# Performance work log

Hardware: AMD Instinct MI355X
Metric: run time of the kernel (lower is better)

The kernel has to match this reference:

```python
"""One layer of a hybrid bidirectional encoder trunk applied to two request groups that share the same weights.

Inputs:  x_prompt (BATCH, SEQ, D_MODEL), x_sample (DEC_BATCH, DEC_SEQ, D_MODEL),
         p_prompt (DEPTH, BATCH, SEQ, 256), p_sample (DEPTH, DEC_BATCH, DEC_SEQ, 256), weights.
Outputs: (y_prompt (BATCH, SEQ, D_MODEL), y_sample (DEC_BATCH, DEC_SEQ, D_MODEL)).

Layer: h = RMSNorm(x); z = h @ W_in (single combined projection, columns split between
the RWKV-7 branch, the 2-D neighbourhood-attention branch and the two merge gates);
branch outputs are projected to D_MODEL, merged by per-channel sigmoid gates, passed
through one output projection and added to x; then RMSNorm + SwiGLU FFN residual; then
the gated per-layer input embedding is added. A final RMSNorm closes the trunk.
"""
import jax, jax.numpy as jnp
from jax import lax
import numpy as np

D_MODEL = 1024
BATCH = 1
SEQ = 16384
DEPTH = 1
DEC_BATCH = 16
DEC_SEQ = 2048

HEAD_DIM = 64
RWKV_WIDTH = D_MODEL // 2
RWKV_HEADS = RWKV_WIDTH // HEAD_DIM
NA_WIDTH = D_MODEL // 2
NA_HEADS = NA_WIDTH // HEAD_DIM
DECAY_LORA = 64
AAA_LORA = 64
GATE_LORA = 128
GRID_W = 64
NA_ROWS = 8
NA_COLS = 16
D_FF = -(-8 * D_MODEL // (3 * 256)) * 256
PLE_DIM = 256
NORM_EPS = 1e-6
GN_EPS = 64e-5
RWKV_SIZES = (RWKV_WIDTH, RWKV_WIDTH, RWKV_WIDTH, DECAY_LORA, DECAY_LORA, AAA_LORA, AAA_LORA, GATE_LORA)
RWKV_SPLITS = tuple(int(s) for s in np.cumsum(RWKV_SIZES)[:-1])
RWKV_IN = sum(RWKV_SIZES)
NA_IN = 3 * NA_WIDTH
GATE_IN = 2 * D_MODEL
D_IN = RWKV_IN + NA_IN + GATE_IN


def rmsnorm(x, g):
    xf = x.astype(jnp.float32)
    y = xf * lax.rsqrt(jnp.mean(xf * xf, axis=-1, keepdims=True) + NORM_EPS)
    return (y * g.astype(jnp.float32)).astype(x.dtype)


def centred_shift(z, mu_prev, mu_next):
    zp = jnp.pad(z[:, :-1], ((0, 0), (1, 0), (0, 0)))
    zn = jnp.pad(z[:, 1:], ((0, 0), (0, 1), (0, 0)))
    return z + mu_prev * (zp - z) + mu_next * (zn - z)


def wkv7_scan(r, w, k, v, a, b, reverse):
    """Directional RWKV-7 recurrence. Inputs (B, T, H, N) float32; returns (B, T, H, N).
    State S (B, H, N_v, N_k): S <- S diag(w) + (S a) b^T + v k^T ; y = S r.
    Forward reads the state including token t, backward reads it before adding t."""
    B, T, H, N = r.shape
    xs = tuple(jnp.moveaxis(t, 1, 0) for t in (r, w, k, v, a, b))

    def step(S, inp):
        r_t, w_t, k_t, v_t, a_t, b_t = inp
        S_new = (S * w_t[:, :, None, :]
                 + jnp.einsum('bhvk,bhk->bhv', S, a_t)[..., None] * b_t[:, :, None, :]
                 + v_t[..., None] * k_t[:, :, None, :])
        y = jnp.einsum('bhvk,bhk->bhv', S if reverse else S_new, r_t)
        return S_new, y

    S0 = jnp.zeros((B, H, N, N), jnp.float32)
    _, ys = lax.scan(step, S0, xs, reverse=reverse)
    return jnp.moveaxis(ys, 0, 1)


def rwkv7_branch(z, L):
    """z: (B, T, RWKV_IN) projected columns -> (B, T, RWKV_WIDTH)."""
    B, T, _ = z.shape
    f32 = jnp.float32
    z = centred_shift(z, L['mu_prev'], L['mu_next'])
    r, k, v, wd_f, wd_b, ad_f, ad_b, gd = jnp.split(z, RWKV_SPLITS, axis=-1)
    r, k, v = r.astype(f32), k.astype(f32), v.astype(f32)

    def decay(wd, w0, w2):
        w = -jax.nn.softplus(-(w0.astype(f32) + (jnp.tanh(wd) @ w2).astype(f32))) - 0.5
        return jnp.exp(-jnp.exp(w))

    def rate(ad, a0, a2):
        return jax.nn.sigmoid(a0.astype(f32) + (ad @ a2).astype(f32))

    w_f = decay(wd_f, L['w0_f'], L['w2_f'])
    w_b = decay(wd_b, L['w0_b'], L['w2_b'])
    a_f = rate(ad_f, L['a0_f'], L['a2_f'])
    a_b = rate(ad_b, L['a0_b'], L['a2_b'])
    g = (jax.nn.sigmoid(gd) @ L['g2']).astype(f32)
    k_a = L['k_a'].astype(f32)
    k_f = k * (1.0 + (a_f - 1.0) * k_a)
    k_b = k * (1.0 + (a_b - 1.0) * k_a)

    hd = lambda t: t.reshape(B, T, RWKV_HEADS, HEAD_DIM)
    kk = hd(k * L['k_k'].astype(f32))
    kk = kk / jnp.maximum(jnp.sqrt(jnp.sum(kk * kk, axis=-1, keepdims=True)), 1e-12)
    rh, vh = hd(r), hd(v)
    o = (wkv7_scan(rh, hd(w_f), hd(k_f), vh, -kk, kk * hd(a_f), False)
         + wkv7_scan(rh, hd(w_b), hd(k_b), vh, -kk, kk * hd(a_b), True))
    mu = jnp.mean(o, axis=-1, keepdims=True)
    var = jnp.mean(jnp.square(o - mu), axis=-1, keepdims=True)
    o = (o - mu) * lax.rsqrt(var + GN_EPS)
    o = o.reshape(B, T, RWKV_WIDTH) * L['lnx_w'].astype(f32) + L['lnx_b'].astype(f32)
    bonus = jnp.sum(rh * hd(0.5 * (k_f + k_b)) * L['r_k'].astype(f32), axis=-1, keepdims=True) * vh
    o = o + bonus.reshape(B, T, RWKV_WIDTH)
    return (o * g).astype(z.dtype)


def neighbourhood_attention(q, k, v, rpb):
    """q, k, v: (B, T, NA_WIDTH); rpb: (NA_HEADS, 2*NA_ROWS-1, 2*NA_COLS-1).
    Each token at grid (row, col) attends to the kh x NA_COLS window of neighbours,
    clamped inside the grid. Returns (B, T, NA_WIDTH)."""
    B, T, _ = q.shape
    rows = T // GRID_W
    kh = min(NA_ROWS, rows)
    shp = (B, rows, GRID_W, NA_HEADS, HEAD_DIM)
    q, k, v = q.reshape(shp), k.reshape(shp), v.reshape(shp)
    row_start = jnp.clip(jnp.arange(rows) - kh // 2, 0, rows - kh)
    cols = jnp.arange(GRID_W)
    col_idx = (jnp.clip(cols - NA_COLS // 2, 0, GRID_W - NA_COLS)[:, None]
               + jnp.arange(NA_COLS)[None, :])
    dc_idx = col_idx - cols[:, None] + (NA_COLS - 1)
    col_bias = rpb.astype(jnp.float32)[:, :, dc_idx]
    scale = HEAD_DIM ** -0.5

    def row_block(r):
        rs = row_start[r]
        kr = lax.dynamic_slice_in_dim(k, rs, kh, axis=1)[:, :, col_idx]
        vr = lax.dynamic_slice_in_dim(v, rs, kh, axis=1)[:, :, col_idx]
        qr = lax.dynamic_index_in_dim(q, r, axis=1, keepdims=False)
        s = jnp.einsum('bwhd,biwjhd->bhwij', qr, kr).astype(jnp.float32) * scale
        dr = rs + jnp.arange(kh) - r + (NA_ROWS - 1)
        bias = jnp.take(col_bias, dr, axis=1)
        s = s + jnp.transpose(bias, (0, 2, 1, 3))[None]
        p = jax.nn.softmax(s.reshape(B, NA_HEADS, GRID_W, kh * NA_COLS), axis=-1)
        p = p.reshape(s.shape).astype(v.dtype)
        return jnp.einsum('bhwij,biwjhd->bwhd', p, vr)

    out = lax.map(row_block, jnp.arange(rows))
    return jnp.moveaxis(out, 0, 1).reshape(B, T, NA_WIDTH)


def encoder_layer(x, p, L):
    h = rmsnorm(x, L['g_mix'])
    z = h @ L['w_in']
    z_rwkv = z[..., :RWKV_IN]
    z_na = z[..., RWKV_IN:RWKV_IN + NA_IN]
    z_gate = z[..., RWKV_IN + NA_IN:]
    u_a = rwkv7_branch(z_rwkv, L)
    q, k, v = jnp.split(z_na, 3, axis=-1)
    u_n = neighbourhood_attention(q, k, v, L['rpb'])
    gate_a, gate_n = jnp.split(jax.nn.sigmoid(z_gate), 2, axis=-1)
    m = gate_a * (u_a @ L['w_br_a']) + gate_n * (u_n @ L['w_br_n'])
    x = x + m @ L['w_out']
    h = rmsnorm(x, L['g_ffn'])
    x = x + (jax.nn.silu(h @ L['w_gate']) * (h @ L['w_up'])) @ L['w_down']
    x = x + (p @ L['w_ple']) * jax.nn.sigmoid(rmsnorm(x, L['g_ple']) @ L['w_pg'])
    return x


def trunk(x, p, layers, g_final):
    for i in range(DEPTH):
        L = {name: arr[i] for name, arr in layers.items()}
        x = encoder_layer(x, p[i], L)
    return rmsnorm(x, g_final)


def setup_inputs(seed: int = 0) -> dict:
    key = jax.random.key(seed)
    ks = iter(jax.random.split(key, 40))

    def nrm(shape, scale):
        return scale * jax.random.normal(next(ks), shape, jnp.float32)

    def gain(shape):
        return 1.0 + nrm(shape, 0.02)

    def unif(shape, lo, hi):
        return jax.random.uniform(next(ks), shape, jnp.float32, lo, hi)

    return {
        'x_prompt': nrm((BATCH, SEQ, D_MODEL), 1.0),
        'x_sample': nrm((DEC_BATCH, DEC_SEQ, D_MODEL), 1.0),
        'p_prompt': nrm((DEPTH, BATCH, SEQ, PLE_DIM), 1.0),
        'p_sample': nrm((DEPTH, DEC_BATCH, DEC_SEQ, PLE_DIM), 1.0),
        'g_mix': gain((DEPTH, D_MODEL)),
        'w_in': nrm((DEPTH, D_MODEL, D_IN), D_MODEL ** -0.5),
        'mu_prev': unif((DEPTH, RWKV_IN), 0.0, 0.5),
        'mu_next': unif((DEPTH, RWKV_IN), 0.0, 0.5),
        'w0_f': unif((DEPTH, RWKV_WIDTH), -5.0, -1.0),
        'w2_f': nrm((DEPTH, DECAY_LORA, RWKV_WIDTH), 0.3 * DECAY_LORA ** -0.5),
        'w0_b': unif((DEPTH, RWKV_WIDTH), -5.0, -1.0),
        'w2_b': nrm((DEPTH, DECAY_LORA, RWKV_WIDTH), 0.3 * DECAY_LORA ** -0.5),
        'a0_f': nrm((DEPTH, RWKV_WIDTH), 0.1),
        'a2_f': nrm((DEPTH, AAA_LORA, RWKV_WIDTH), 0.5 * AAA_LORA ** -0.5),
        'a0_b': nrm((DEPTH, RWKV_WIDTH), 0.1),
        'a2_b': nrm((DEPTH, AAA_LORA, RWKV_WIDTH), 0.5 * AAA_LORA ** -0.5),
        'g2': nrm((DEPTH, GATE_LORA, RWKV_WIDTH), GATE_LORA ** -0.5),
        'k_k': 0.85 + nrm((DEPTH, RWKV_WIDTH), 0.02),
        'k_a': gain((DEPTH, RWKV_WIDTH)),
        'r_k': nrm((DEPTH, RWKV_HEADS, HEAD_DIM), 0.1),
        'lnx_w': gain((DEPTH, RWKV_WIDTH)),
        'lnx_b': nrm((DEPTH, RWKV_WIDTH), 0.01),
        'rpb': nrm((DEPTH, NA_HEADS, 2 * NA_ROWS - 1, 2 * NA_COLS - 1), 0.1),
        'w_br_a': nrm((DEPTH, RWKV_WIDTH, D_MODEL), RWKV_WIDTH ** -0.5),
        'w_br_n': nrm((DEPTH, NA_WIDTH, D_MODEL), NA_WIDTH ** -0.5),
        'w_out': nrm((DEPTH, D_MODEL, D_MODEL), D_MODEL ** -0.5),
        'g_ffn': gain((DEPTH, D_MODEL)),
        'w_gate': nrm((DEPTH, D_MODEL, D_FF), D_MODEL ** -0.5),
        'w_up': nrm((DEPTH, D_MODEL, D_FF), D_MODEL ** -0.5),
        'w_down': nrm((DEPTH, D_FF, D_MODEL), D_FF ** -0.5),
        'g_ple': gain((DEPTH, D_MODEL)),
        'w_ple': nrm((DEPTH, PLE_DIM, D_MODEL), PLE_DIM ** -0.5),
        'w_pg': nrm((DEPTH, D_MODEL, D_MODEL), D_MODEL ** -0.5),
        'g_final': gain((D_MODEL,)),
    }


def reference(x_prompt, x_sample, p_prompt, p_sample, g_mix, w_in, mu_prev, mu_next,
              w0_f, w2_f, w0_b, w2_b, a0_f, a2_f, a0_b, a2_b, g2, k_k, k_a, r_k,
              lnx_w, lnx_b, rpb, w_br_a, w_br_n, w_out, g_ffn, w_gate, w_up, w_down,
              g_ple, w_ple, w_pg, g_final):
    layers = {
        'g_mix': g_mix, 'w_in': w_in, 'mu_prev': mu_prev, 'mu_next': mu_next,
        'w0_f': w0_f, 'w2_f': w2_f, 'w0_b': w0_b, 'w2_b': w2_b,
        'a0_f': a0_f, 'a2_f': a2_f, 'a0_b': a0_b, 'a2_b': a2_b,
        'g2': g2, 'k_k': k_k, 'k_a': k_a, 'r_k': r_k, 'lnx_w': lnx_w, 'lnx_b': lnx_b,
        'rpb': rpb, 'w_br_a': w_br_a, 'w_br_n': w_br_n, 'w_out': w_out,
        'g_ffn': g_ffn, 'w_gate': w_gate, 'w_up': w_up, 'w_down': w_down,
        'g_ple': g_ple, 'w_ple': w_ple, 'w_pg': w_pg,
    }
    y_prompt = trunk(x_prompt, p_prompt, layers, g_final)
    y_sample = trunk(x_sample, p_sample, layers, g_final)
    return (y_prompt, y_sample)
```

## Files before the change

kernel.hip:

```cpp
#include <hip/hip_runtime.h>
#include <hip/hip_cooperative_groups.h>
#include <cstdio>
#include <cstdint>
namespace cg = cooperative_groups;

#ifndef SKIP_SCAN
#define SKIP_SCAN 0
#endif
#ifndef SKIP_NA
#define SKIP_NA 0
#endif
#ifndef REP_SCAN
#define REP_SCAN 0
#endif
#ifndef REP_MISC
#define REP_MISC 0
#endif
#ifndef REP_NA
#define REP_NA 0
#endif
#ifndef REP_SYNC
#define REP_SYNC 0
#endif
#ifndef KSTAGGER
#define KSTAGGER 1
#endif
#ifndef REP_GEMM
#define REP_GEMM 0
#endif
#ifndef MK_MULTI
#define MK_MULTI 0
#endif

#define DEV __device__ __forceinline__
#define VT ((int)(threadIdx.x & 255))
#define VB ((int)(blockIdx.x * 2 + (threadIdx.x >> 8)))
#define VG ((int)(gridDim.x * 2))

typedef unsigned short bf16_t;
typedef short bf16x8 __attribute__((ext_vector_type(8)));
typedef short bf16x4 __attribute__((ext_vector_type(4)));
typedef float f32x4 __attribute__((ext_vector_type(4)));
typedef float f32x2 __attribute__((ext_vector_type(2)));
typedef unsigned u32x4 __attribute__((ext_vector_type(4)));
typedef unsigned u32x2 __attribute__((ext_vector_type(2)));

constexpr int NT = 49152, NTP = 16384, DM = 1024, ZW = 3456, DFF = 2816;
constexpr int CH = 256, NCHUNK = NT / CH, NSUB = CH / 16;
constexpr int NPH = 13;

constexpr size_t OFF_WIN_T = 4096;
constexpr size_t OFF_WBRA_T = OFF_WIN_T + (size_t)5504 * 1024 * 2;
constexpr size_t OFF_WBRN_T = OFF_WBRA_T + (size_t)1024 * 512 * 2;
constexpr size_t OFF_WOUT_T = OFF_WBRN_T + (size_t)1024 * 512 * 2;
constexpr size_t OFF_WGATE_T = OFF_WOUT_T + (size_t)1024 * 1024 * 2;
constexpr size_t OFF_WUP_T = OFF_WGATE_T + (size_t)2816 * 1024 * 2;
constexpr size_t OFF_WDOWN_T = OFF_WUP_T + (size_t)2816 * 1024 * 2;
constexpr size_t OFF_WPLE_T = OFF_WDOWN_T + (size_t)2816 * 1024 * 2;
constexpr size_t OFF_WPG_T = OFF_WPLE_T + (size_t)1024 * 256 * 2;
constexpr size_t OFF_HMIX = OFF_WPG_T + (size_t)1024 * 1024 * 2;
constexpr size_t OFF_Z = OFF_HMIX + (size_t)NT * 1024 * 2;
constexpr size_t OFF_UA = OFF_Z + (size_t)NT * ZW * 2;
constexpr size_t OFF_LORA = OFF_UA + (size_t)NT * 512 * 2;
constexpr size_t WS_END1 = OFF_LORA + 196608 * 2;
constexpr size_t OFF_RSS = WS_END1;
constexpr size_t WS_END3 = OFF_RSS + (size_t)NT * 4 * 4;
constexpr size_t OFF_X1 = OFF_HMIX;
constexpr size_t OFF_ACT = OFF_X1 + (size_t)NT * 1024 * 4;
constexpr size_t WS_END2 = OFF_ACT + (size_t)NT * DFF * 2;
static_assert(WS_END1 <= 536870912ull && WS_END2 <= 536870912ull && WS_END3 <= 536870912ull, "workspace");
constexpr size_t OUT_PBF = (size_t)NT * 1024 * 2;

constexpr int LDS_BYTES = 131072;

struct Params {
    const float* in[34];
    float* out;
    unsigned char* ws;
    int ph_lo, ph_hi;
};

typedef __bf16 bf16x2n __attribute__((ext_vector_type(2)));
DEV unsigned pk2(float lo, float hi) { const f32x2 v = {lo, hi}; return __builtin_bit_cast(unsigned, __builtin_convertvector(v, bf16x2n)); }
DEV float bf_lo(unsigned u) { return __uint_as_float(u << 16); }
DEV float bf_hi(unsigned u) { return __uint_as_float(u & 0xffff0000u); }
DEV f32x4 ld4bf(const bf16_t* p) { u32x2 u = *(const u32x2*)p; return (f32x4){bf_lo(u.x), bf_hi(u.x), bf_lo(u.y), bf_hi(u.y)}; }
DEV void st4bf(bf16_t* p, f32x4 v) { u32x2 u; u.x = pk2(v[0], v[1]); u.y = pk2(v[2], v[3]); *(u32x2*)p = u; }
DEV float wave_sum(float v) {
#pragma unroll
    for (int o = 32; o > 0; o >>= 1) v += __shfl_xor(v, o);
    return v;
}
DEV float dpp_x1(float v) { return __int_as_float(__builtin_amdgcn_update_dpp(0, __float_as_int(v), 0xB1, 0xF, 0xF, true)); }
DEV float dpp_x2(float v) { return __int_as_float(__builtin_amdgcn_update_dpp(0, __float_as_int(v), 0x4E, 0xF, 0xF, true)); }
DEV float dpp_hm(float v) { return __int_as_float(__builtin_amdgcn_update_dpp(0, __float_as_int(v), 0x141, 0xF, 0xF, true)); }
DEV float dpp_rm(float v) { return __int_as_float(__builtin_amdgcn_update_dpp(0, __float_as_int(v), 0x140, 0xF, 0xF, true)); }
DEV float sum16(float v) { v += dpp_x1(v); v += dpp_x2(v); v += dpp_hm(v); v += dpp_rm(v); return v; }
DEV float sigmoidf_(float x) { return __builtin_amdgcn_rcpf(1.f + __expf(-x)); }
DEV const float* xrow(const Params& p, int t) { return t < NTP ? p.in[0] + (size_t)t * DM : p.in[1] + (size_t)(t - NTP) * DM; }
DEV const float* prow(const Params& p, int t) { return t < NTP ? p.in[2] + (size_t)t * 256 : p.in[3] + (size_t)(t - NTP) * 256; }

template <int rmode = 0>
DEV void transpose_tile(const float* __restrict__ W, int K, int N, bf16_t* __restrict__ Wt, int tile, float* lds) {
    const int ntn = N / 64, kb = tile / ntn, nb = tile % ntn, k0 = kb * 64, n0 = nb * 64, tid = VT;
#pragma unroll
    for (int i = 0; i < 16; ++i) { const int kk = (tid >> 6) + 4 * i; lds[kk * 65 + (tid & 63)] = W[(size_t)(k0 + kk) * N + n0 + (tid & 63)]; }
    __syncthreads();
    const int n = tid >> 2, kq = tid & 3;
    unsigned w[8];
#pragma unroll
    for (int j = 0; j < 8; ++j) w[j] = pk2(lds[(kq * 16 + 2 * j) * 65 + n], lds[(kq * 16 + 2 * j + 1) * 65 + n]);
    const int nsrc = n0 + n, nrow = rmode == 0 ? nsrc : ((nsrc >> 4) * 32 + (nsrc & 15) + (rmode == 2 ? 16 : 0));
    u32x4* dst = (u32x4*)(Wt + (size_t)nrow * K + k0 + kq * 16);
    dst[0] = (u32x4){w[0], w[1], w[2], w[3]};
    dst[1] = (u32x4){w[4], w[5], w[6], w[7]};
    __syncthreads();
}

DEV void norm_row_bf16(const float* __restrict__ src, const float* __restrict__ g, bf16_t* __restrict__ dst, int lane) {
    f32x4 v[4]; float s = 0.f;
#pragma unroll
    for (int j = 0; j < 4; ++j) { v[j] = *(const f32x4*)(src + j * 256 + lane * 4); s += v[j][0] * v[j][0] + v[j][1] * v[j][1] + v[j][2] * v[j][2] + v[j][3] * v[j][3]; }
    s = wave_sum(s);
    const float r = 1.0f / sqrtf(s * (1.f / 1024.f) + 1e-6f);
#pragma unroll
    for (int j = 0; j < 4; ++j) { const f32x4 gg = *(const f32x4*)(g + j * 256 + lane * 4); st4bf(dst + j * 256 + lane * 4, v[j] * r * gg); }
}
DEV void norm_row_f32(const float* __restrict__ src, const float* __restrict__ g, float* __restrict__ dst, int lane) {
    f32x4 v[4]; float s = 0.f;
#pragma unroll
    for (int j = 0; j < 4; ++j) { v[j] = *(const f32x4*)(src + j * 256 + lane * 4); s += v[j][0] * v[j][0] + v[j][1] * v[j][1] + v[j][2] * v[j][2] + v[j][3] * v[j][3]; }
    s = wave_sum(s);
    const float r = 1.0f / sqrtf(s * (1.f / 1024.f) + 1e-6f);
#pragma unroll
    for (int j = 0; j < 4; ++j) { const f32x4 gg = *(const f32x4*)(g + j * 256 + lane * 4); *(f32x4*)(dst + j * 256 + lane * 4) = v[j] * r * gg; }
}

DEV void phase0(const Params& p, unsigned char* ldsb) {
    float* lds = (float*)ldsb;
    constexpr int T0 = 16 * 86, T1 = 8 * 16, T2 = 8 * 16, T3 = 16 * 16, T4 = 16 * 44, T5 = 16 * 44, T6 = 44 * 16, T7 = 4 * 16, T8 = 16 * 16;
    constexpr int NTILES = T0 + T1 + T2 + T3 + T4 + T5 + T6 + T7 + T8 + 48;
    for (int it = VB; it < NTILES; it += VG) {
        int r = it;
        if (r < T0) { transpose_tile(p.in[5], 1024, 5504, (bf16_t*)(p.ws + OFF_WIN_T), r, lds); continue; } r -= T0;
        if (r < T1) { transpose_tile(p.in[23], 512, 1024, (bf16_t*)(p.ws + OFF_WBRA_T), r, lds); continue; } r -= T1;
        if (r < T2) { transpose_tile(p.in[24], 512, 1024, (bf16_t*)(p.ws + OFF_WBRN_T), r, lds); continue; } r -= T2;
        if (r < T3) { transpose_tile(p.in[25], 1024, 1024, (bf16_t*)(p.ws + OFF_WOUT_T), r, lds); continue; } r -= T3;
        if (r < T4) { transpose_tile<1>(p.in[27], 1024, 2816, (bf16_t*)(p.ws + OFF_WGATE_T), r, lds); continue; } r -= T4;
        if (r < T5) { transpose_tile<2>(p.in[28], 1024, 2816, (bf16_t*)(p.ws + OFF_WGATE_T), r, lds); continue; } r -= T5;
        if (r < T6) { transpose_tile(p.in[29], 2816, 1024, (bf16_t*)(p.ws + OFF_WDOWN_T), r, lds); continue; } r -= T6;
        if (r < T7) { transpose_tile(p.in[31], 256, 1024, (bf16_t*)(p.ws + OFF_WPLE_T), r, lds); continue; } r -= T7;
        if (r < T8) { transpose_tile(p.in[32], 1024, 1024, (bf16_t*)(p.ws + OFF_WPG_T), r, lds); continue; } r -= T8;
        bf16_t* lb = (bf16_t*)(p.ws + OFF_LORA);
        if (r < 8) { transpose_tile(p.in[9], 64, 512, lb, r, lds); continue; } r -= 8;
        if (r < 8) { transpose_tile(p.in[11], 64, 512, lb + 32768, r, lds); continue; } r -= 8;
        if (r < 8) { transpose_tile(p.in[13], 64, 512, lb + 65536, r, lds); continue; } r -= 8;
        if (r < 8) { transpose_tile(p.in[15], 64, 512, lb + 98304, r, lds); continue; } r -= 8;
        transpose_tile(p.in[16], 128, 512, lb + 131072, r, lds);
    }
    const int wave = VT >> 6, lane = VT & 63;
    bf16_t* hmix = (bf16_t*)(p.ws + OFF_HMIX);
    for (int t = VB * 4 + wave; t < NT; t += VG * 4) norm_row_bf16(xrow(p, t), p.in[4], hmix + (size_t)t * DM, lane);
}

DEV void gemm_acc(f32x4 (&acc)[4][4], const bf16_t* __restrict__ A, int lda, const bf16_t* __restrict__ Bt, int ldb, int K, unsigned char* lds) {
    const int tid = VT, wid = tid >> 6, lane = tid & 63, wr = wid >> 1, wc = wid & 1, fr = lane & 15, fq = lane >> 4;
    const int lr = tid >> 3, lc = tid & 7;
    const bf16_t* ga = A + (size_t)lr * lda + lc * 8;
    const bf16_t* gb = Bt + (size_t)lr * ldb + lc * 8;
    const size_t sa32 = (size_t)32 * lda, sb32 = (size_t)32 * ldb;
    const int soff = lr * 128 + ((lc ^ (lr & 7)) << 4);
    u32x4 ra[4], rb[4];
    const int nk = K >> 6;
#pragma unroll
    for (int i = 0; i < 4; ++i) { ra[i] = *(const u32x4*)(ga + i * sa32); rb[i] = *(const u32x4*)(gb + i * sb32); }
#pragma unroll
    for (int i = 0; i < 4; ++i) { *(u32x4*)(lds + soff + i * 4096) = ra[i]; *(u32x4*)(lds + 16384 + soff + i * 4096) = rb[i]; }
    __syncthreads();
#pragma unroll 1
    for (int kt = 0; kt < nk; ++kt) {
        const bool more = (kt + 1) < nk;
        if (more) {
#pragma unroll
            for (int i = 0; i < 4; ++i) { ra[i] = *(const u32x4*)(ga + i * sa32 + (kt + 1) * 64); rb[i] = *(const u32x4*)(gb + i * sb32 + (kt + 1) * 64); }
        }
        const unsigned char* sa = lds + (kt & 1) * 32768;
        const unsigned char* sb = sa + 16384;
#pragma unroll
        for (int ks = 0; ks < 2; ++ks) {
            bf16x8 af[4], bfr[4];
            const int ch = ((ks * 4 + fq) ^ (fr & 7)) << 4;
#pragma unroll
            for (int m = 0; m < 4; ++m) af[m] = *(const bf16x8*)(sa + (wr * 64 + m * 16 + fr) * 128 + ch);
#pragma unroll
            for (int n = 0; n < 4; ++n) bfr[n] = *(const bf16x8*)(sb + (wc * 64 + n * 16 + fr) * 128 + ch);
#pragma unroll
            for (int m = 0; m < 4; ++m)
#pragma unroll
                for (int n = 0; n < 4; ++n) acc[m][n] = __builtin_amdgcn_mfma_f32_16x16x32_bf16(bfr[n], af[m], acc[m][n], 0, 0, 0);
        }
        if (more) {
            unsigned char* d = lds + ((kt + 1) & 1) * 32768;
#pragma unroll
            for (int i = 0; i < 4; ++i) { *(u32x4*)(d + soff + i * 4096) = ra[i]; *(u32x4*)(d + 16384 + soff + i * 4096) = rb[i]; }
        }
        __syncthreads();
    }
}
DEV void zero_acc(f32x4 (&acc)[4][4]) {
#pragma unroll
    for (int m = 0; m < 4; ++m)
#pragma unroll
        for (int n = 0; n < 4; ++n) acc[m][n] = (f32x4){0.f, 0.f, 0.f, 0.f};
}

struct TileIter {
    int ntn, per_xcd, i, step, x, rows_x;
    DEV void init(int ntm, int ntn_) {
        ntn = ntn_;
// ... 641 lines not shown
DEV void tile256_flush(unsigned char* lds, bf16_t* dst, int ld, int row0, int col0, int oz) {
    __syncthreads();
#pragma unroll
    for (int k = 0; k < 16; ++k) {
        const int idx = (int)threadIdx.x + 512 * k + oz, rl = idx >> 5, ch = idx & 31;
        const u32x4 v = *(const u32x4*)(lds + rl * 512 + ((ch ^ (rl & 31)) << 4));
        *(u32x4*)(dst + (size_t)(row0 + rl) * ld + col0 + ch * 8) = v;
    }
    __syncthreads();
}

template <bool ADD>
DEV void tile256_gate_bf16(unsigned char* lds, const bf16_t* gate, const bf16_t* addend, bf16_t* dst, int ld, const f32x4 (&acc)[8][4], int oz) {
    const int tid = threadIdx.x, wid = tid >> 6, lane = tid & 63, wr = wid >> 2, wc = wid & 3, fr = lane & 15, fq = lane >> 4;
#pragma unroll
    for (int half = 0; half < 2; ++half) {
        asm volatile("s_waitcnt vmcnt(0)" ::: "memory");
#pragma unroll 2
        for (int i = 0; i < 8; ++i) {
            const int r0 = wid * 16 + 2 * i + oz, rl = r0 + (lane >> 5);
            const size_t go = (size_t)(half * 128 + rl) * ld + (((lane & 31) ^ (rl & 31)) << 3);
            __builtin_amdgcn_global_load_lds((const unsigned*)(gate + go), (unsigned*)(lds + r0 * 512), 16, 0, 0);
            if (ADD) __builtin_amdgcn_global_load_lds((const unsigned*)(addend + go), (unsigned*)(lds + 65536 + r0 * 512), 16, 0, 0);
        }
        asm volatile("s_waitcnt vmcnt(0)" ::: "memory");
        __syncthreads();
        if (wr == half) {
#pragma unroll
            for (int m = 0; m < 8; ++m)
#pragma unroll
                for (int n = 0; n < 4; ++n) {
                    const int rl = m * 16 + fr + oz, cl = wc * 64 + n * 16 + fq * 4;
                    unsigned char* q = lds + rl * 512 + (((cl >> 3) ^ (rl & 31)) << 4) + ((cl & 7) << 1);
                    const u32x2 gu = *(const u32x2*)q;
                    f32x4 v = (f32x4){bf_lo(gu.x), bf_hi(gu.x), bf_lo(gu.y), bf_hi(gu.y)} * acc[m][n];
                    if (ADD) { const u32x2 mu = *(const u32x2*)(q + 65536); v += (f32x4){bf_lo(mu.x), bf_hi(mu.x), bf_lo(mu.y), bf_hi(mu.y)}; }
                    u32x2 o; o.x = pk2(v[0], v[1]); o.y = pk2(v[2], v[3]);
                    *(u32x2*)q = o;
                }
        }
        __syncthreads();
#pragma unroll 4
        for (int k = 0; k < 8; ++k) {
            const int idx = tid + 512 * k + oz, rl = idx >> 5, ch = idx & 31;
            const u32x4 v = *(const u32x4*)(lds + rl * 512 + ((ch ^ (rl & 31)) << 4));
            *(u32x4*)(dst + (size_t)(half * 128 + rl) * ld + ch * 8) = v;
        }
        __syncthreads();
    }
}

DEV void phase5(const Params& p, unsigned char* lds_all) {
    const bf16_t* hmix = (const bf16_t*)(p.ws + OFF_HMIX);
    const bf16_t* wt = (const bf16_t*)(p.ws + OFF_WIN_T);
    const bf16_t* wa = (const bf16_t*)(p.ws + OFF_WBRA_T);
    const bf16_t* wn = (const bf16_t*)(p.ws + OFF_WBRN_T);
    const bf16_t* ua = (const bf16_t*)(p.ws + OFF_UA);
    const bf16_t* z = (const bf16_t*)(p.ws + OFF_Z);
    bf16_t* mb = (bf16_t*)p.out;
    bf16_t* tb = (bf16_t*)((unsigned char*)p.out + OUT_PBF);
    TileIter256 ti; ti.init(NT / 256, 4);
    for (int tm_, tn_; ti.next(tm_, tn_);) {
        const int row0 = tm_ * 256, col0 = tn_ * 256;
        EPI256_COORDS
        f32x4 acc[8][4];
        zero_acc256(acc); gemm256_acc(acc, hmix + (size_t)row0 * DM, DM, wt + (size_t)(ZW + col0) * DM, DM, DM, lds_all);
        int oz1; asm volatile("s_mov_b32 %0, 0" : "=s"(oz1));
#pragma unroll
        for (int m = 0; m < 8; ++m)
#pragma unroll
            for (int n = 0; n < 4; ++n) {
                f32x4 v;
#pragma unroll
                for (int j = 0; j < 4; ++j) v[j] = sigmoidf_(acc[m][n][j]);
                u32x2 u; u.x = pk2(v[0], v[1]); u.y = pk2(v[2], v[3]);
                tile256_put(lds_all, wr_ * 128 + m * 16 + fr_ + oz1, wc_ * 64 + n * 16 + fq_ * 4, u);
            }
        tile256_flush(lds_all, mb, DM, row0, col0, oz1);
        zero_acc256(acc); gemm256_acc(acc, ua + (size_t)row0 * 512, 512, wa + (size_t)col0 * 512, 512, 512, lds_all);
        int oz2; asm volatile("s_mov_b32 %0, 0" : "=s"(oz2));
        { bf16_t* mt = mb + (size_t)row0 * DM + col0; tile256_gate_bf16<false>(lds_all, mt, mt, mt, DM, acc, oz2); }
        zero_acc256(acc); gemm256_acc(acc, hmix + (size_t)row0 * DM, DM, wt + (size_t)(ZW + 1024 + col0) * DM, DM, DM, lds_all);
        int oz3; asm volatile("s_mov_b32 %0, 0" : "=s"(oz3));
#pragma unroll
        for (int m = 0; m < 8; ++m)
#pragma unroll
            for (int n = 0; n < 4; ++n) {
                f32x4 v;
#pragma unroll
                for (int j = 0; j < 4; ++j) v[j] = sigmoidf_(acc[m][n][j]);
                u32x2 u; u.x = pk2(v[0], v[1]); u.y = pk2(v[2], v[3]);
                tile256_put(lds_all, wr_ * 128 + m * 16 + fr_ + oz3, wc_ * 64 + n * 16 + fq_ * 4, u);
            }
        tile256_flush(lds_all, tb, DM, row0, col0, oz3);
        zero_acc256(acc); gemm256_acc(acc, z + (size_t)row0 * ZW + 1920, ZW, wn + (size_t)col0 * 512, 512, 512, lds_all);
        int oz4; asm volatile("s_mov_b32 %0, 0" : "=s"(oz4));
        { bf16_t* mt = mb + (size_t)row0 * DM + col0; tile256_gate_bf16<true>(lds_all, tb + (size_t)row0 * DM + col0, mt, mt, DM, acc, oz4); }
    }
}

template <bool NORM = false>
DEV void tile256_resid_f32(unsigned char* lds, const float* src, float* dst, const f32x4 (&acc)[8][4], int oz,
                           bf16_t* hu = nullptr, const float* gain = nullptr, float* rss = nullptr) {
    const int tid = threadIdx.x, wid = tid >> 6, lane = tid & 63, wr = wid >> 2, wc = wid & 3, fr = lane & 15, fq = lane >> 4;
#pragma unroll
    for (int half = 0; half < 2; ++half) {
        asm volatile("s_waitcnt vmcnt(0)" ::: "memory");
#pragma unroll 2
        for (int i = 0; i < 16; ++i) {
            const int rl = wid * 16 + i + oz;
            const float* g = src + (size_t)(half * 128 + rl) * DM + ((lane ^ (rl & 63)) << 2);
            __builtin_amdgcn_global_load_lds((const unsigned*)g, (unsigned*)(lds + rl * 1024), 16, 0, 0);
        }
        asm volatile("s_waitcnt vmcnt(0)" ::: "memory");
        __syncthreads();
        if (wr == half) {
#pragma unroll
            for (int m = 0; m < 8; ++m)
#pragma unroll
                for (int n = 0; n < 4; ++n) {
                    const int rl = m * 16 + fr + oz, ch = (wc * 64 + n * 16 + fq * 4) >> 2;
                    f32x4* q = (f32x4*)(lds + rl * 1024 + ((ch ^ (rl & 63)) << 4));
                    *q = *q + acc[m][n];
                }
        }
        __syncthreads();
        f32x4 g4 = (f32x4){0.f, 0.f, 0.f, 0.f};
        if (NORM) g4 = *(const f32x4*)(gain + lane * 4);
#pragma unroll 4
        for (int k = 0; k < 16; ++k) {
            const int idx = tid + 512 * k + oz, rl = idx >> 6, ch = idx & 63;
            const f32x4 v = *(const f32x4*)(lds + rl * 1024 + ((ch ^ (rl & 63)) << 4));
            *(f32x4*)(dst + (size_t)(half * 128 + rl) * DM + ch * 4) = v;
            if (NORM) {
                st4bf(hu + (size_t)(half * 128 + rl) * DM + ch * 4, v * g4);
                const float ss = wave_sum((v[0] * v[0] + v[1] * v[1]) + (v[2] * v[2] + v[3] * v[3]));
                if (lane == 0) rss[(size_t)(half * 128 + rl) * 4] = ss;
            }
        }
        __syncthreads();
    }
}

DEV void phase6(const Params& p, unsigned char* lds_all) {
    const bf16_t* mb = (const bf16_t*)p.out;
    const bf16_t* wo = (const bf16_t*)(p.ws + OFF_WOUT_T);
    float* x1 = (float*)(p.ws + OFF_X1);
    TileIter256 ti; ti.init(NT / 256, 4);
    for (int tm_, tn_; ti.next(tm_, tn_);) {
        const int row0 = tm_ * 256, col0 = tn_ * 256;
        f32x4 acc[8][4]; zero_acc256(acc);
        gemm256_acc(acc, mb + (size_t)row0 * DM, DM, wo + (size_t)col0 * DM, DM, DM, lds_all);
        int oz; asm volatile("s_mov_b32 %0, 0" : "=s"(oz));
        tile256_resid_f32(lds_all, xrow(p, row0) + col0, x1 + (size_t)row0 * DM + col0, acc, oz);
    }
}

DEV void phase_norm(const Params& p, const float* g, bool with_p) {
    const float* x1 = (const float*)(p.ws + OFF_X1);
    bf16_t* hb = (bf16_t*)p.out;
    const int wave = VT >> 6, lane = VT & 63;
    for (int t = VB * 4 + wave; t < NT; t += VG * 4) {
        norm_row_bf16(x1 + (size_t)t * DM, g, hb + (size_t)t * DM, lane);
        if (with_p) {
            bf16_t* pb = (bf16_t*)((unsigned char*)p.out + OUT_PBF);
            const f32x4 v = *(const f32x4*)(prow(p, t) + lane * 4);
            st4bf(pb + (size_t)t * 256 + lane * 4, v);
        }
    }
}

DEV void phase8(const Params& p, unsigned char* lds_all) {
    const bf16_t* h2 = (const bf16_t*)p.out;
    const bf16_t* wgu = (const bf16_t*)(p.ws + OFF_WGATE_T);
    bf16_t* act = (bf16_t*)(p.ws + OFF_ACT);
    TileIter256 ti; ti.init(NT / 256, 2 * DFF / 256);
    for (int tm_, tn_; ti.next(tm_, tn_);) {
        const int row0 = tm_ * 256, col0 = tn_ * 256;
        f32x4 acc[8][4]; zero_acc256(acc);
        gemm256_acc(acc, h2 + (size_t)row0 * DM, DM, wgu + (size_t)col0 * DM, DM, DM, lds_all);
        EPI256_COORDS
        int oz; asm volatile("s_mov_b32 %0, 0" : "=s"(oz));
#pragma unroll
        for (int m = 0; m < 8; ++m)
#pragma unroll
            for (int q = 0; q < 2; ++q) {
                f32x4 v;
#pragma unroll
                for (int j = 0; j < 4; ++j) { const float gq = acc[m][2 * q][j]; v[j] = gq * sigmoidf_(gq) * acc[m][2 * q + 1][j]; }
                const int rl = wr_ * 128 + m * 16 + fr_ + oz, cl = wc_ * 32 + q * 16 + fq_ * 4;
                u32x2 u; u.x = pk2(v[0], v[1]); u.y = pk2(v[2], v[3]);
                *(u32x2*)(lds_all + rl * 256 + (((cl >> 3) ^ (rl & 15)) << 4) + ((cl & 7) << 1)) = u;
            }
        __syncthreads();
#pragma unroll
        for (int k = 0; k < 8; ++k) {
            const int idx = tid_ + 512 * k + oz, rl = idx >> 4, ch = idx & 15;
            const u32x4 v = *(const u32x4*)(lds_all + rl * 256 + ((ch ^ (rl & 15)) << 4));
            *(u32x4*)(act + (size_t)(row0 + rl) * DFF + tn_ * 128 + ch * 8) = v;
        }
        __syncthreads();
    }
}

DEV void phase9(const Params& p, unsigned char* lds_all) {
    const bf16_t* act = (const bf16_t*)(p.ws + OFF_ACT);
    const bf16_t* wd = (const bf16_t*)(p.ws + OFF_WDOWN_T);
    float* x1 = (float*)(p.ws + OFF_X1);
    TileIter256 ti; ti.init(NT / 256, 4);
    for (int tm_, tn_; ti.next(tm_, tn_);) {
        const int row0 = tm_ * 256, col0 = tn_ * 256;
        f32x4 acc[8][4]; zero_acc256(acc);
        gemm256_acc(acc, act + (size_t)row0 * DFF, DFF, wd + (size_t)col0 * DFF, DFF, DFF, lds_all);
        int oz; asm volatile("s_mov_b32 %0, 0" : "=s"(oz));
        float* xt = x1 + (size_t)row0 * DM + col0;
        tile256_resid_f32<true>(lds_all, xt, xt, acc, oz, (bf16_t*)p.out + (size_t)row0 * DM + col0, p.in[30] + col0,
                                (float*)(p.ws + OFF_RSS) + (size_t)row0 * 4 + tn_);
    }
}

DEV void phase11(const Params& p, unsigned char* lds_all) {
    const bf16_t* h3 = (const bf16_t*)p.out;
    const bf16_t* pb = (const bf16_t*)((const unsigned char*)p.out + OUT_PBF);
    const bf16_t* wp = (const bf16_t*)(p.ws + OFF_WPLE_T);
    const bf16_t* wg = (const bf16_t*)(p.ws + OFF_WPG_T);
    bf16_t* tb = (bf16_t*)(p.ws + OFF_ACT);
    float* x1 = (float*)(p.ws + OFF_X1);
    TileIter256 ti; ti.init(NT / 256, 4);
    for (int tm_, tn_; ti.next(tm_, tn_);) {
        const int row0 = tm_ * 256, col0 = tn_ * 256;
        EPI256_COORDS
        f32x4 acc[8][4];
        zero_acc256(acc); gemm256_acc(acc, h3 + (size_t)row0 * DM, DM, wg + (size_t)col0 * DM, DM, DM, lds_all);
        int oz1; asm volatile("s_mov_b32 %0, 0" : "=s"(oz1));
#pragma unroll
        for (int m = 0; m < 8; ++m) {
            const f32x4 sq = *(const f32x4*)((const float*)(p.ws + OFF_RSS) + (size_t)(EPI256_ROW(m) + oz1) * 4);
            const float rs = 1.0f / sqrtf(((sq[0] + sq[1]) + (sq[2] + sq[3])) * (1.f / 1024.f) + 1e-6f);
#pragma unroll
            for (int n = 0; n < 4; ++n) {
                f32x4 v;
#pragma unroll
                for (int j = 0; j < 4; ++j) v[j] = sigmoidf_(acc[m][n][j] * rs);
                u32x2 u; u.x = pk2(v[0], v[1]); u.y = pk2(v[2], v[3]);
                tile256_put(lds_all, wr_ * 128 + m * 16 + fr_ + oz1, wc_ * 64 + n * 16 + fq_ * 4, u);
            }
        }
        tile256_flush(lds_all, tb, DM, row0, col0, oz1);
        zero_acc256(acc); gemm256_acc(acc, pb + (size_t)row0 * 256, 256, wp + (size_t)col0 * 256, 256, 256, lds_all);
        int oz2; asm volatile("s_mov_b32 %0, 0" : "=s"(oz2));
        const float* __restrict__ xin = x1; float* __restrict__ xo = x1;
        __builtin_amdgcn_sched_barrier(0);
#pragma unroll
        for (int m = 0; m < 8; ++m) {
            __builtin_amdgcn_sched_barrier(0);
            const size_t ro = (size_t)(EPI256_ROW(m) + oz2) * DM;
            f32x4 t[4], g[4];
#pragma unroll
            for (int n = 0; n < 4; ++n) { t[n] = *(const f32x4*)(xin + ro + EPI256_COL(n)); g[n] = ld4bf(tb + ro + EPI256_COL(n)); }
#pragma unroll
            for (int n = 0; n < 4; ++n) *(f32x4*)(xo + ro + EPI256_COL(n)) = t[n] + acc[m][n] * g[n];
        }
    }
}

DEV void phase12(const Params& p) {
    const float* x1 = (const float*)(p.ws + OFF_X1);
    const int wave = VT >> 6, lane = VT & 63;
    for (int t = VB * 4 + wave; t < NT; t += VG * 4) norm_row_f32(x1 + (size_t)t * DM, p.in[33], p.out + (size_t)t * DM, lane);
}

DEV void fast_barrier(unsigned* cnt, unsigned target) {
    asm volatile("s_waitcnt vmcnt(0)" ::: "memory");
    __syncthreads();
    if (threadIdx.x == 0) {
        __builtin_amdgcn_fence(__ATOMIC_RELEASE, "agent");
        asm volatile("s_waitcnt vmcnt(0)" ::: "memory");
        __hip_atomic_fetch_add(cnt, 1u, __ATOMIC_RELAXED, __HIP_MEMORY_SCOPE_AGENT);
        while (__hip_atomic_load(cnt, __ATOMIC_RELAXED, __HIP_MEMORY_SCOPE_AGENT) < target) __builtin_amdgcn_s_sleep(1);
        __builtin_amdgcn_fence(__ATOMIC_ACQUIRE, "agent");
        asm volatile("s_waitcnt vmcnt(0)" ::: "memory");
    }
    __syncthreads();
}

__global__ void __launch_bounds__(512) mega(Params p) {
    extern __shared__ __attribute__((aligned(16))) unsigned char lds_all[];
    unsigned char* lds = lds_all + (threadIdx.x >> 8) * 65536;
    cg::grid_group grid = cg::this_grid();
#define PH(n) if (p.ph_lo <= (n) && (n) < p.ph_hi)
#define GS(n) if (p.ph_lo <= (n) && (n) + 1 < p.ph_hi) { if ((n) == 0) grid.sync(); else fast_barrier((unsigned*)p.ws, (unsigned)(n) * gridDim.x); }
    PH(0) { phase0(p, lds); if (REP_MISC) { __syncthreads(); phase0(p, lds); } }
    GS(0)
    PH(1) { phase1(p, lds_all); if (REP_GEMM) phase1(p, lds_all); }
    GS(1)
    PH(2) phase2(p, lds);
    GS(2)
    PH(3) phase_l2(p, lds);
    GS(3)
    PH(4) { if (!SKIP_SCAN) phase4(p, lds); }
    GS(4)
    PH(5) { phase5(p, lds_all); if (REP_GEMM) phase5(p, lds_all); }
    GS(5)
    PH(6) { phase6(p, lds_all); if (REP_GEMM) phase6(p, lds_all); }
    GS(6)
    PH(7) { phase_norm(p, p.in[26], true); if (REP_MISC) phase_norm(p, p.in[26], true); }
    GS(7)
    PH(8) { phase8(p, lds_all); if (REP_GEMM) phase8(p, lds_all); }
    GS(8)
    PH(9) phase9(p, lds_all);
    GS(9)
    PH(10) { }
    GS(10)
    PH(11) phase11(p, lds_all);
    GS(11)
    PH(12) { phase12(p); if (REP_MISC) phase12(p); }
}

extern "C" void kernel_launch(void* const* d_in, const int* in_sizes, int n_in, void* d_out, int out_size, void* d_ws, size_t ws_size, hipStream_t stream) {
    static int grid_blocks = 0;
    if (!grid_blocks) {
        int dev = 0, cus = 0, per_cu = 0;
        hipGetDevice(&dev);
        hipDeviceGetAttribute(&cus, hipDeviceAttributeMultiprocessorCount, dev);
        hipFuncSetAttribute((const void*)mega, hipFuncAttributeMaxDynamicSharedMemorySize, LDS_BYTES);
        hipOccupancyMaxActiveBlocksPerMultiprocessor(&per_cu, (const void*)mega, 512, LDS_BYTES);
        if (per_cu < 1) per_cu = 1;
        if (per_cu > 1) per_cu = 1;
        grid_blocks = cus * per_cu;
        if (n_in != 34 || ws_size < WS_END1 || ws_size < WS_END2) fprintf(stderr, "kernel_launch: unexpected n_in %d / ws %zu\n", n_in, ws_size);
    }
    hipMemsetAsync(d_ws, 0, 256, stream);
    Params p{};
    for (int i = 0; i < 34; ++i) p.in[i] = (const float*)d_in[i];
    p.out = (float*)d_out;
    p.ws = (unsigned char*)d_ws;
#if MK_MULTI
    for (int ph = 0; ph < NPH; ++ph) {
        p.ph_lo = ph; p.ph_hi = ph + 1;
        hipLaunchKernelGGL(mega, dim3(grid_blocks), dim3(512), LDS_BYTES, stream, p);
    }
#else
    p.ph_lo = 0; p.ph_hi = NPH;
    void* args[] = {&p};
    hipError_t e = hipLaunchCooperativeKernel((const void*)mega, dim3(grid_blocks), dim3(512), args, LDS_BYTES, stream);
    if (e != hipSuccess) fprintf(stderr, "cooperative launch failed: %s (grid %d)\n", hipGetErrorString(e), grid_blocks);
#endif
}
```

Measured before the change: 4.945 ms.

## Fuse FFN pre-norm into output-projection epilogue and apply rsqrt in gate GEMM

The separate RMSNorm pass before the FFN is removed. The output-projection epilogue now writes the gain-scaled unnormalised bf16 residual and per-tile partial sums of squares. The gate/up GEMM applies the per-row reciprocal RMS in its epilogue, which is valid because the scale is per row. Phase 7 now only converts the per-layer embedding to bf16, and the buffer roles of p.out and the OUT_PBF region are swapped. This saves one full read of the f32 residual stream, at the cost of extra epilogue work and small precision differences from normalising after the bf16 rounding.

New measurement: 4.945 ms. About the same (-0.0%).

```diff
diff --git a/kernel.hip b/kernel.hip
--- a/kernel.hip
+++ b/kernel.hip
@@ -64,7 +64,7 @@
 constexpr size_t OFF_LORA = OFF_UA + (size_t)NT * 512 * 2;
 constexpr size_t WS_END1 = OFF_LORA + 196608 * 2;
 constexpr size_t OFF_RSS = WS_END1;
-constexpr size_t WS_END3 = OFF_RSS + (size_t)NT * 4 * 4;
+constexpr size_t WS_END3 = OFF_RSS + (size_t)2 * NT * 4 * 4;
 constexpr size_t OFF_X1 = OFF_HMIX;
 constexpr size_t OFF_ACT = OFF_X1 + (size_t)NT * 1024 * 4;
 constexpr size_t WS_END2 = OFF_ACT + (size_t)NT * DFF * 2;
@@ -1012,7 +1012,9 @@
         f32x4 acc[8][4]; zero_acc256(acc);
         gemm256_acc(acc, mb + (size_t)row0 * DM, DM, wo + (size_t)col0 * DM, DM, DM, lds_all);
         int oz; asm volatile("s_mov_b32 %0, 0" : "=s"(oz));
-        tile256_resid_f32(lds_all, xrow(p, row0) + col0, x1 + (size_t)row0 * DM + col0, acc, oz);
+        tile256_resid_f32<true>(lds_all, xrow(p, row0) + col0, x1 + (size_t)row0 * DM + col0, acc, oz,
+                                (bf16_t*)((unsigned char*)p.out + OUT_PBF) + (size_t)row0 * DM + col0, p.in[26] + col0,
+                                (float*)(p.ws + OFF_RSS) + (size_t)NT * 4 + (size_t)row0 * 4 + tn_);
     }
 }
 
@@ -1030,8 +1032,18 @@
     }
 }
 
+DEV void phase_pconv(const Params& p) {
+    bf16_t* pb = (bf16_t*)p.out;
+    const int wave = VT >> 6, lane = VT & 63;
+    for (int t = VB * 4 + wave; t < NT; t += VG * 4) {
+        const f32x4 v = *(const f32x4*)(prow(p, t) + lane * 4);
+        st4bf(pb + (size_t)t * 256 + lane * 4, v);
+    }
+}
+
 DEV void phase8(const Params& p, unsigned char* lds_all) {
-    const bf16_t* h2 = (const bf16_t*)p.out;
+    const bf16_t* h2 = (const bf16_t*)((const unsigned char*)p.out + OUT_PBF);
+    const float* rss1 = (const float*)(p.ws + OFF_RSS) + (size_t)NT * 4;
     const bf16_t* wgu = (const bf16_t*)(p.ws + OFF_WGATE_T);
     bf16_t* act = (bf16_t*)(p.ws + OFF_ACT);
     TileIter256 ti; ti.init(NT / 256, 2 * DFF / 256);
@@ -1042,16 +1054,19 @@
         EPI256_COORDS
         int oz; asm volatile("s_mov_b32 %0, 0" : "=s"(oz));
 #pragma unroll
-        for (int m = 0; m < 8; ++m)
+        for (int m = 0; m < 8; ++m) {
+            const f32x4 sq = *(const f32x4*)(rss1 + (size_t)(EPI256_ROW(m) + oz) * 4);
+            const float rs = 1.0f / sqrtf(((sq[0] + sq[1]) + (sq[2] + sq[3])) * (1.f / 1024.f) + 1e-6f);
 #pragma unroll
             for (int q = 0; q < 2; ++q) {
                 f32x4 v;
 #pragma unroll
-                for (int j = 0; j < 4; ++j) { const float gq = acc[m][2 * q][j]; v[j] = gq * sigmoidf_(gq) * acc[m][2 * q + 1][j]; }
+                for (int j = 0; j < 4; ++j) { const float gq = acc[m][2 * q][j] * rs; v[j] = gq * sigmoidf_(gq) * (acc[m][2 * q + 1][j] * rs); }
                 const int rl = wr_ * 128 + m * 16 + fr_ + oz, cl = wc_ * 32 + q * 16 + fq_ * 4;
                 u32x2 u; u.x = pk2(v[0], v[1]); u.y = pk2(v[2], v[3]);
                 *(u32x2*)(lds_all + rl * 256 + (((cl >> 3) ^ (rl & 15)) << 4) + ((cl & 7) << 1)) = u;
             }
+        }
         __syncthreads();
 #pragma unroll
         for (int k = 0; k < 8; ++k) {
@@ -1074,14 +1089,14 @@
         gemm256_acc(acc, act + (size_t)row0 * DFF, DFF, wd + (size_t)col0 * DFF, DFF, DFF, lds_all);
         int oz; asm volatile("s_mov_b32 %0, 0" : "=s"(oz));
         float* xt = x1 + (size_t)row0 * DM + col0;
-        tile256_resid_f32<true>(lds_all, xt, xt, acc, oz, (bf16_t*)p.out + (size_t)row0 * DM + col0, p.in[30] + col0,
+        tile256_resid_f32<true>(lds_all, xt, xt, acc, oz, (bf16_t*)((unsigned char*)p.out + OUT_PBF) + (size_t)row0 * DM + col0, p.in[30] + col0,
                                 (float*)(p.ws + OFF_RSS) + (size_t)row0 * 4 + tn_);
     }
 }
 
 DEV void phase11(const Params& p, unsigned char* lds_all) {
-    const bf16_t* h3 = (const bf16_t*)p.out;
-    const bf16_t* pb = (const bf16_t*)((const unsigned char*)p.out + OUT_PBF);
+    const bf16_t* h3 = (const bf16_t*)((const unsigned char*)p.out + OUT_PBF);
+    const bf16_t* pb = (const bf16_t*)p.out;
     const bf16_t* wp = (const bf16_t*)(p.ws + OFF_WPLE_T);
     const bf16_t* wg = (const bf16_t*)(p.ws + OFF_WPG_T);
     bf16_t* tb = (bf16_t*)(p.ws + OFF_ACT);
@@ -1164,7 +1179,7 @@
     GS(5)
     PH(6) { phase6(p, lds_all); if (REP_GEMM) phase6(p, lds_all); }
     GS(6)
-    PH(7) { phase_norm(p, p.in[26], true); if (REP_MISC) phase_norm(p, p.in[26], true); }
+    PH(7) phase_pconv(p);
     GS(7)
     PH(8) { phase8(p, lds_all); if (REP_GEMM) phase8(p, lds_all); }
     GS(8)
```
